# Optimization experiments

Measured on AMD Instinct MI355X. Metric: run time of the kernel, lower is better.

The kernel has to match this reference:

```python
"""Hybrid bidirectional encoder trunk (DEPTH=2 interleaved layers), applied to two request groups with the same weights.

Layer i: h = RMSNorm(x); z = h @ w_in[i] (one combined input projection) whose columns are partitioned into
  [token-mixer group (3*MIX_WIDTH) | memory cross-attention queries (XATTN_WIDTH) | SiLU gate (BRANCH_WIDTH)].
  token mixer (i mod 2):
    0: gated short convolution  B * conv3_centred(C * u)   (depthwise, width 3, bidirectional)
    1: 2-D neighbourhood attention over the (ROWS, GRID_W) token grid, min(8, ROWS) x 16 clamped window,
       learned per-head bias over the 2-D offset
  memory branch: 4-head cross-attention into RMSNorm(mem) (256 memory tokens)
  y = concat(mixer_out, memory_out) * silu(gate); x = x + y @ w_out[i].
Final RMSNorm.
Inputs:  x_prompt (BATCH, SEQ, D_MODEL), x_sample (DEC_BATCH, DEC_SEQ, D_MODEL),
         mem_prompt (BATCH, N_MEM, D_MODEL), mem_sample (DEC_BATCH, N_MEM, D_MODEL), weights.
Outputs: (y_prompt (BATCH, SEQ, D_MODEL), y_sample (DEC_BATCH, DEC_SEQ, D_MODEL)).
"""
import jax, jax.numpy as jnp
from jax import lax
import numpy as np

D_MODEL = 1024
BATCH = 4
SEQ = 8192
DEPTH = 2
DEC_BATCH = 1
DEC_SEQ = 16384

GRID_W = 64
N_MEM = 256
MIX_WIDTH = 3 * D_MODEL // 2
XATTN_WIDTH = D_MODEL // 2
BRANCH_WIDTH = MIX_WIDTH + XATTN_WIDTH
IN_WIDTH = 3 * MIX_WIDTH + XATTN_WIDTH + BRANCH_WIDTH
NA_HEAD_DIM = 64
NA_HEADS = MIX_WIDTH // NA_HEAD_DIM
XATTN_HEADS = 4
XATTN_HEAD_DIM = XATTN_WIDTH // XATTN_HEADS
CONV_WIDTH = 3
NA_WIN_H = 8
NA_WIN_W = 16
NA_QBLOCK_W = 16
NA_KBLOCK_W = NA_QBLOCK_W + NA_WIN_W
N_CONV_LAYERS = (DEPTH + 1) // 2
N_NA_LAYERS = DEPTH // 2
RMS_EPS = 1e-6
NEG_INF = -1e30


def rms_norm(x, w):
    x32 = x.astype(jnp.float32)
    y = x32 * lax.rsqrt(jnp.mean(x32 * x32, axis=-1, keepdims=True) + RMS_EPS)
    return (y * w.astype(jnp.float32)).astype(x.dtype)


def short_conv_mixer(b_gate, c_gate, u, conv_w, conv_b):
    seq = u.shape[1]
    half = CONV_WIDTH // 2
    v = jnp.pad(c_gate * u, ((0, 0), (half, half), (0, 0)))
    conv = sum(v[:, j:j + seq] * conv_w[j] for j in range(CONV_WIDTH)) + conv_b
    return b_gate * conv


def _na_column_tables():
    n_cb = GRID_W // NA_QBLOCK_W
    qcol = np.arange(GRID_W).reshape(n_cb, NA_QBLOCK_W)
    kstart = np.clip(np.arange(n_cb) * NA_QBLOCK_W - NA_WIN_W // 2, 0, GRID_W - NA_KBLOCK_W)
    kcol = kstart[:, None] + np.arange(NA_KBLOCK_W)[None, :]
    cstart = np.clip(qcol - NA_WIN_W // 2, 0, GRID_W - NA_WIN_W)
    rel = kcol[:, None, :] - cstart[:, :, None]
    valid = (rel >= 0) & (rel < NA_WIN_W)
    dx = np.clip(kcol[:, None, :] - qcol[:, :, None] + NA_WIN_W - 1, 0, 2 * NA_WIN_W - 2)
    return kcol.astype(np.int32), valid, dx.astype(np.int32)


def neighborhood_attention(q, k, v, rpb):
    bsz, seq = q.shape[0], q.shape[1]
    rows = seq // GRID_W
    win_h = min(NA_WIN_H, rows)
    n_cb = GRID_W // NA_QBLOCK_W
    kcol_np, valid_np, dx_np = _na_column_tables()
    kcol = jnp.asarray(kcol_np)
    mask = jnp.asarray(valid_np)[:, :, None, :]
    dx = jnp.asarray(dx_np)
    scale = NA_HEAD_DIM ** -0.5
    kg = k.reshape(bsz, rows, GRID_W, NA_HEADS, NA_HEAD_DIM)
    vg = v.reshape(bsz, rows, GRID_W, NA_HEADS, NA_HEAD_DIM)
    q_rows = jnp.moveaxis(q.reshape(bsz, rows, GRID_W, NA_HEADS, NA_HEAD_DIM), 1, 0)
    q_rows = q_rows.reshape(rows, bsz, n_cb, NA_QBLOCK_W, NA_HEADS, NA_HEAD_DIM)

    def one_row(args):
        r, q_r = args
        r0 = jnp.clip(r - win_h // 2, 0, rows - win_h)
        k_r = lax.dynamic_slice_in_dim(kg, r0, win_h, axis=1)
        v_r = lax.dynamic_slice_in_dim(vg, r0, win_h, axis=1)
        k_b = k_r[:, :, kcol]
        v_b = v_r[:, :, kcol]
        s = jnp.einsum('bnihd,banjhd->bhniaj', q_r, k_b).astype(jnp.float32) * scale
        dy = r0 + jnp.arange(win_h) - r + NA_WIN_H - 1
        bias = rpb[:, dy[:, None, None, None], dx[None]]
        s = s + jnp.transpose(bias, (0, 2, 3, 1, 4)).astype(jnp.float32)
        s = jnp.where(mask, s, NEG_INF)
        p = jax.nn.softmax(s.reshape(s.shape[:4] + (-1,)), axis=-1).reshape(s.shape)
        o = jnp.einsum('bhniaj,banjhd->bnihd', p.astype(v_b.dtype), v_b)
        return o.reshape(bsz, GRID_W, NA_HEADS, NA_HEAD_DIM)

    out = lax.map(one_row, (jnp.arange(rows), q_rows))
    return jnp.moveaxis(out, 0, 1).reshape(bsz, seq, NA_HEADS * NA_HEAD_DIM)


def memory_attention(q, mem_k, mem_v):
    bsz, seq = q.shape[0], q.shape[1]
    s = jnp.einsum('bshd,bmhd->bhsm', q, mem_k).astype(jnp.float32) * (XATTN_HEAD_DIM ** -0.5)
    p = jax.nn.softmax(s, axis=-1)
    o = jnp.einsum('bhsm,bmhd->bshd', p.astype(mem_v.dtype), mem_v)
    return o.reshape(bsz, seq, XATTN_WIDTH)


def _trunk(x, mem, norm_w, w_in, w_out, mem_norm_w, w_mem_kv, conv_w, conv_b, na_rpb, final_norm_w):
    bsz, seq, _ = x.shape
    splits = [MIX_WIDTH, 2 * MIX_WIDTH, 3 * MIX_WIDTH, 3 * MIX_WIDTH + XATTN_WIDTH]
    for i in range(DEPTH):
        h = rms_norm(x, norm_w[i])
        z = h @ w_in[i]
        p0, p1, p2, q_mem, gate = jnp.split(z, splits, axis=-1)
        if i % 2 == 0:
            mix = short_conv_mixer(p0, p1, p2, conv_w[i // 2], conv_b[i // 2])
        else:
            hs = (bsz, seq, NA_HEADS, NA_HEAD_DIM)
            mix = neighborhood_attention(p0.reshape(hs), p1.reshape(hs), p2.reshape(hs), na_rpb[i // 2])
        mkv = rms_norm(mem, mem_norm_w[i]) @ w_mem_kv[i]
        mk, mv = jnp.split(mkv, 2, axis=-1)
        ms = (mem.shape[0], mem.shape[1], XATTN_HEADS, XATTN_HEAD_DIM)
        xo = memory_attention(q_mem.reshape(bsz, seq, XATTN_HEADS, XATTN_HEAD_DIM), mk.reshape(ms), mv.reshape(ms))
        y = jnp.concatenate([mix, xo], axis=-1) * jax.nn.silu(gate)
        x = x + y @ w_out[i]
    return rms_norm(x, final_norm_w)


def setup_inputs(seed: int = 0) -> dict:
    key = jax.random.key(seed)
    ks = jax.random.split(key, 13)
    f32 = jnp.float32

    def nrm(k, shape, s):
        return jax.random.normal(k, shape, f32) * s

    return {
        'x_prompt': nrm(ks[0], (BATCH, SEQ, D_MODEL), 1.0),
        'x_sample': nrm(ks[1], (DEC_BATCH, DEC_SEQ, D_MODEL), 1.0),
        'mem_prompt': nrm(ks[2], (BATCH, N_MEM, D_MODEL), 1.0),
        'mem_sample': nrm(ks[3], (DEC_BATCH, N_MEM, D_MODEL), 1.0),
        'norm_w': 1.0 + nrm(ks[4], (DEPTH, D_MODEL), 0.02),
        'w_in': nrm(ks[5], (DEPTH, D_MODEL, IN_WIDTH), D_MODEL ** -0.5),
        'w_out': nrm(ks[6], (DEPTH, BRANCH_WIDTH, D_MODEL), BRANCH_WIDTH ** -0.5),
        'mem_norm_w': 1.0 + nrm(ks[7], (DEPTH, D_MODEL), 0.02),
        'w_mem_kv': nrm(ks[8], (DEPTH, D_MODEL, 2 * XATTN_WIDTH), D_MODEL ** -0.5),
        'conv_w': nrm(ks[9], (N_CONV_LAYERS, CONV_WIDTH, MIX_WIDTH), CONV_WIDTH ** -0.5),
        'conv_b': nrm(ks[10], (N_CONV_LAYERS, MIX_WIDTH), 0.02),
        'na_rpb': nrm(ks[11], (N_NA_LAYERS, NA_HEADS, 2 * NA_WIN_H - 1, 2 * NA_WIN_W - 1), 0.1),
        'final_norm_w': 1.0 + nrm(ks[12], (D_MODEL,), 0.02),
    }


def reference(x_prompt, x_sample, mem_prompt, mem_sample, norm_w, w_in, w_out, mem_norm_w, w_mem_kv,
              conv_w, conv_b, na_rpb, final_norm_w):
    y_prompt = _trunk(x_prompt, mem_prompt, norm_w, w_in, w_out, mem_norm_w, w_mem_kv,
                      conv_w, conv_b, na_rpb, final_norm_w)
    y_sample = _trunk(x_sample, mem_sample, norm_w, w_in, w_out, mem_norm_w, w_mem_kv,
                      conv_w, conv_b, na_rpb, final_norm_w)
    return (y_prompt, y_sample)
```

## Files before the change

kernel.hip:

```cpp
#include <hip/hip_runtime.h>
#include <cstdio>
#include <cstdint>
namespace pg8 {
#define PG8_LAS __attribute__((address_space(3)))
typedef unsigned short bf16_t;
typedef short bf16x8 __attribute__((ext_vector_type(8)));
typedef float f32x4 __attribute__((ext_vector_type(4)));
typedef unsigned u32x4 __attribute__((ext_vector_type(4)));
constexpr int BM = 256, BK = 64, HALF = 128, HTB = HALF * BK * 2  , STAGE_BYTES = 8 * HTB, NXCD = 8, WGM = 8;

__host__ __device__ __forceinline__ int lds_byte(int r, int c) { const int st = (r >> 4) * 2 + (c >> 5), rr = r & 15, cc = c & 31, ob = rr * 64 + cc * 2; return st * 1024 + (ob ^ (((ob >> 9) & 1) << 5)); }
__host__ __device__ __forceinline__ void stage_rc(int b, int& R, int& C) { const int st = b / 1024, sb = b % 1024, swz = sb ^ (((sb >> 9) & 1) << 5); R = (st >> 1) * 16 + swz / 64; C = (st & 1) * 32 + (swz % 64) / 2; }
__host__ __device__ __forceinline__ int perm32(int rho) { const int n = rho >> 4, i = rho & 15; return 8 * (i >> 2) + 4 * n + (i & 3); }

struct Unit { int pm, pn; };
struct Gemm { const bf16_t* A; const bf16_t* Bt; int M, N, K; };

struct StaticOrder {
    int nM, nN, nwg, G, c;
    __host__ __device__ void init(int M, int N, int G_, int c_) { nM = M / BM; nN = N / BM; nwg = nM * nN; G = G_; c = c_; }
    __host__ __device__ bool next(int i, Unit& u) const {
        const long L = (long)i * G + c; if (L >= nwg) return false;
        int wgid = (int)L; { const int q = nwg / NXCD, r = nwg % NXCD, xcd = wgid % NXCD, off = wgid / NXCD; wgid = (xcd < r ? xcd * (q + 1) : r * (q + 1) + (xcd - r) * q) + off; }
        const int nig = WGM * nN, gid = wgid / nig, fm = gid * WGM, gsz = (nM - fm) < WGM ? (nM - fm) : WGM;
// ... 84 lines not shown
        }
        const int lane = fq * 16 + fr, wid = wr * 4 + wc, chl = 16 * wc + 4 * fq, ch0 = 64 * u.pn + chl;
        const f32x4 w0 = *(const f32x4*)(cw + ch0), w1 = *(const f32x4*)(cw + 1536 + ch0), w2 = *(const f32x4*)(cw + 3072 + ch0), bb = *(const f32x4*)(cb + ch0);
        PG8_LAS float* xb = (PG8_LAS float*)(xl + 16384);
        f32x4 v[2][4];
#pragma unroll
        for (int ai = 0; ai < 2; ++ai) {
#pragma unroll
            for (int m = 0; m < 4; ++m) v[ai][m] = acc[ai][0][m][1] * acc[ai][1][m][0];
            const int blk = 2 * ai + wr;
            if (fr == 0) *(PG8_LAS f32x4*)(xb + (blk * 2 + 0) * 64 + chl) = v[ai][0];
            if (fr == 15) *(PG8_LAS f32x4*)(xb + (blk * 2 + 1) * 64 + chl) = v[ai][3];
        }
        asm volatile("s_waitcnt lgkmcnt(0)" ::: "memory"); __builtin_amdgcn_s_barrier(); asm volatile("" ::: "memory");
        const f32x4 zero4 = (f32x4){0.f, 0.f, 0.f, 0.f};
#pragma unroll
        for (int ai = 0; ai < 2; ++ai) {
            const int blk = 2 * ai + wr;
            f32x4 vprev = zero4, vnext = zero4;
            if (blk > 0) vprev = *(const PG8_LAS f32x4*)(xb + ((blk - 1) * 2 + 1) * 64 + chl);
            if (blk < 3) vnext = *(const PG8_LAS f32x4*)(xb + ((blk + 1) * 2 + 0) * 64 + chl);
#pragma unroll
            for (int m = 0; m < 4; ++m) {
                const f32x4 vc = v[ai][m];
                const f32x4 upa = ror1(vc), upb = (m > 0) ? ror1(v[ai][m > 0 ? m - 1 : 0]) : vprev;
                const f32x4 dna = ror15(vc), dnb = (m < 3) ? ror15(v[ai][m < 3 ? m + 1 : 3]) : vnext;
                const f32x4 up = (fr > 0) ? upa : upb, dn = (fr < 15) ? dna : dnb;
                const f32x4 conv = w0 * up + w1 * vc + w2 * dn + bb;
                const f32x4 p0 = acc[ai][0][m][0], gt = acc[ai][1][m][1];
                f32x4 pg, yv;
#pragma unroll
                for (int e = 0; e < 4; ++e) { pg[e] = p0[e] * silu_f(gt[e]); yv[e] = pg[e] * conv[e]; }
                if ((blk == 0 && m == 0 && fr == 0) || (blk == 3 && m == 3 && fr == 15)) {
                    float* eb = EDGE + (size_t)u.pm * EDGE_TILE_FLOATS + (blk == 0 ? 0 : 3 * 1536) + ch0;
                    *(f32x4*)(eb) = pg; *(f32x4*)(eb + 1536) = vc; *(f32x4*)(eb + 3072) = yv;
                }
                const int row = wr * 64 + m * 16 + fr;
                typedef unsigned u32x2 __attribute__((ext_vector_type(2)));
                u32x2 pk; pk.x = cvt_pk_bf16(yv[0], yv[1]); pk.y = cvt_pk_bf16(yv[2], yv[3]);
                *(PG8_LAS u32x2*)(xl + row * 128 + (((chl >> 2) ^ (row & 15)) << 3)) = pk;
            }
            asm volatile("s_waitcnt lgkmcnt(0)" ::: "memory"); __builtin_amdgcn_s_barrier(); asm volatile("" ::: "memory");
#pragma unroll
            for (int i = 0; i < 2; ++i) {
                const int idx = i * 512 + wid * 64 + lane, row = idx >> 3, c8 = idx & 7;
                u32x4 ov = *(const PG8_LAS u32x4*)(xl + row * 128 + (((2 * c8) ^ (row & 14)) << 3));
                if (row & 1) ov = (u32x4){ov.z, ov.w, ov.x, ov.y};
                *(u32x4*)(Y + (size_t)(u.pm * BM + ai * HALF + row) * 2048 + 64 * u.pn + c8 * 8) = ov;
            }
            if (ai == 0) { asm volatile("s_waitcnt lgkmcnt(0)" ::: "memory"); __builtin_amdgcn_s_barrier(); asm volatile("" ::: "memory"); }
        }
    }
};
struct EpiRes2 {
    static constexpr bool PERM = false, AFTER_DRAIN = false;
    const float* b0; const float* b1; float* out; int split_pm;
    __device__ __forceinline__ void operator()(const f32x4 (&acc)[2][2][4][2], const Unit& u, int wr, int wc, int fr, int fq) const {
        const int row0 = u.pm * BM + wr * 64 + fr, col0 = u.pn * BM + wc * 32 + 4 * fq;
        const float* bsel = (u.pm < split_pm) ? b0 + (size_t)row0 * 1024 : b1 + (size_t)(row0 - split_pm * BM) * 1024;
        float* osel = out + (size_t)row0 * 1024;
#pragma unroll
        for (int ai = 0; ai < 2; ++ai)
#pragma unroll
            for (int m = 0; m < 4; ++m) { const size_t off = (size_t)(ai * HALF + m * 16) * 1024 + col0;
#pragma unroll
                for (int bj = 0; bj < 2; ++bj)
#pragma unroll
                    for (int n = 0; n < 2; ++n) { const f32x4 bs = *(const f32x4*)(bsel + off + bj * HALF + n * 16); *(f32x4*)(osel + off + bj * HALF + n * 16) = bs + acc[ai][bj][m][n]; }
                if (m & 1) asm volatile("" ::: "memory"); }
    }
};
template <class Epi, class Sched, bool ALIGN_EPI = false, bool SP2 = false>
__device__ __forceinline__ void gemm_phase(PG8_LAS unsigned char* lds, const Gemm g, const Sched& S, const Epi& E, const int tid) {
    const int wid = __builtin_amdgcn_readfirstlane(tid >> 6), lane = tid & 63, wr = wid >> 2, wc = wid & 3, fr = lane & 15, fq = lane >> 4;
    const int K = g.K, nt = K / BK;
    unsigned voffA[2], voffB[2];
#pragma unroll
    for (int i = 0; i < 2; ++i) { int R, C; stage_rc(tid * 16 + i * 8192, R, C); const int Rb = Epi::PERM ? ((R & ~31) + perm32(R & 31)) : R;
        voffA[i] = (unsigned)(R * K + C) * 2u; voffB[i] = (unsigned)(Rb * K + C) * 2u; }
    const size_t kstep = (size_t)(BK * 2);
    const size_t hstep = (size_t)HALF * K * 2;
    const size_t tstep = 2 * hstep;
    const unsigned ldsw = (unsigned)wid * 1024u;
    const int aoff = lds_byte(wr * 64 + fr, fq * 8), boff = lds_byte(wc * 32 + fr, fq * 8);
#define PG8_SA(b, h) (((b) * 2 + (h)) * HTB)
#define PG8_SB(b, h) ((4 + (b) * 2 + (h)) * HTB)
#define PG8_STAGE(bufoff, gbase, voff) do { _Pragma("unroll") for (int _i = 0; _i < 2; ++_i) \
        __builtin_amdgcn_global_load_lds((const unsigned*)((const char*)(gbase) + (voff)[_i]), (PG8_LAS unsigned*)(lds + (bufoff) + ldsw + _i * 8192), 16, 0, 0); } while (0)
#define PG8_LDA(dst, b, h) do { _Pragma("unroll") for (int m = 0; m < 4; ++m) _Pragma("unroll") for (int k = 0; k < 2; ++k) dst[m][k] = *(const PG8_LAS bf16x8*)(lds + PG8_SA(b, h) + aoff + m * 2048 + k * 1024); } while (0)
#define PG8_LDB(dst, b, h) do { _Pragma("unroll") for (int n = 0; n < 2; ++n) _Pragma("unroll") for (int k = 0; k < 2; ++k) dst[n][k] = *(const PG8_LAS bf16x8*)(lds + PG8_SB(b, h) + boff + n * 2048 + k * 1024); } while (0)
#define PG8_MMA(ai, bj, At, Bt) do { __builtin_amdgcn_s_setprio(1); _Pragma("unroll") for (int m = 0; m < 4; ++m) _Pragma("unroll") for (int n = 0; n < 2; ++n) _Pragma("unroll") for (int k = 0; k < 2; ++k) \
        acc[ai][bj][m][n] = __builtin_amdgcn_mfma_f32_16x16x32_bf16(Bt[n][k], At[m][k], acc[ai][bj][m][n], 0, 0, 0); __builtin_amdgcn_s_setprio(0); } while (0)
#define PG8_WAIT_V(n) asm volatile("s_waitcnt vmcnt(" #n ")" ::: "memory")
#define PG8_WAIT_L(n) asm volatile("s_waitcnt lgkmcnt(" #n ")" ::: "memory")
#define PG8_BAR __builtin_amdgcn_s_barrier()
#define PG8_SCHED __builtin_amdgcn_sched_barrier(0)
    Unit cur, nxt; int ui = 0;
    if (!S.next(0, cur)) return;
    f32x4 acc[2][2][4][2];
#pragma unroll
    for (int a = 0; a < 2; ++a)
#pragma unroll
        for (int b = 0; b < 2; ++b)
#pragma unroll
            for (int m = 0; m < 4; ++m)
#pragma unroll
                for (int n = 0; n < 2; ++n) acc[a][b][m][n] = (f32x4){0.f, 0.f, 0.f, 0.f};
    bf16x8 At[4][2], B0[2][2], B1[2][2];
    const char* cA = (const char*)g.A + (size_t)cur.pm * tstep; const char* cB = (const char*)g.Bt + (size_t)cur.pn * tstep;
    S.a_ready(cur);
    if constexpr (SP2) {
        PG8_STAGE(PG8_SB(0, 0), cB, voffB); PG8_STAGE(PG8_SB(0, 1), cB + hstep, voffB); PG8_STAGE(PG8_SA(0, 0), cA, voffA); PG8_STAGE(PG8_SA(0, 1), cA + hstep, voffA);
        if (wr == 1) PG8_BAR;
        PG8_WAIT_V(2); PG8_BAR;
        PG8_STAGE(PG8_SB(1, 0), cB + kstep, voffB); PG8_STAGE(PG8_SA(1, 0), cA + kstep, voffA); PG8_STAGE(PG8_SB(1, 1), cB + hstep + kstep, voffB);
        PG8_WAIT_V(6); PG8_BAR;
    } else {
        PG8_STAGE(PG8_SB(0, 0), cB, voffB); PG8_STAGE(PG8_SA(0, 0), cA, voffA); PG8_STAGE(PG8_SB(0, 1), cB + hstep, voffB); PG8_STAGE(PG8_SA(0, 1), cA + hstep, voffA);
        if (wr == 1) PG8_BAR;
        PG8_WAIT_V(4); PG8_BAR;
        PG8_STAGE(PG8_SB(1, 0), cB + kstep, voffB); PG8_STAGE(PG8_SA(1, 0), cA + kstep, voffA); PG8_STAGE(PG8_SB(1, 1), cB + hstep + kstep, voffB);
// ... 462 lines not shown
            }
        }
    LAS float* lsc = (LAS float*)(lds + XSCR_OFF + wid * 128);
    if (hh == 0) lsc[r32] = lsum;
    asm volatile("s_waitcnt lgkmcnt(0)" ::: "memory");
    LAS bf16* stg = (LAS bf16*)(lds + wid * 8192);
#pragma unroll
    for (int r = 0; r < 16; ++r) {
        const int q = crow(r, hh); const float rl = 1.0f / lsc[q];
#pragma unroll
        for (int db = 0; db < 4; ++db) stg[q * 128 + db * 32 + r32] = (bf16)f2bf(o[db][r] * rl);
    }
    asm volatile("s_waitcnt lgkmcnt(0)" ::: "memory");
#pragma unroll
    for (int i = 0; i < 8; ++i) {
        const int idx = i * 64 + lane, row = idx >> 4, ch = idx & 15;
        const u32x4 ov = *(const LAS u32x4*)(stg + row * 128 + ch * 8);
        const size_t grow = (size_t)(row0 + wid * 32 + row);
        const u32x4 gv = *(const GAS u32x4*)(gsrc + grow * gld + ch * 8);
        u32x4 w;
#pragma unroll
        for (int j = 0; j < 4; ++j) w[j] = pk2(bflo(ov[j]) * silu(bflo(gv[j])), bfhi(ov[j]) * silu(bfhi(gv[j])));
        *(GAS u32x4*)(yd + grow * yld + ch * 8) = w;
    }
    __syncthreads();
}
}

__device__ __forceinline__ void phase_img(const bf16* MKV, unsigned char* KIMG, unsigned char* VTIMG, int gt, int NGT) {
    for (int it = gt; it < 40 * 4096; it += NGT) {
        const int img = it >> 12, key = (it >> 4) & 255, c = it & 15, ls = img >> 2, h = img & 3;
        const v4u v = *(const GAS v4u*)(MKV + ((size_t)ls * 256 + key) * DM + h * 128 + c * 8);
        *(GAS v4u*)(KIMG + (size_t)img * 65536 + key * 256 + ((c ^ (key & 15)) << 4)) = v;
    }
    for (int it = gt; it < 40 * 4096; it += NGT) {
        const int img = it >> 12, d = (it >> 5) & 127, c = it & 31, ls = img >> 2, h = img & 3;
        const bf16* vsrc = MKV + (size_t)ls * 256 * DM + 512 + h * 128 + d;
        unsigned short e[8];
#pragma unroll
        for (int j = 0; j < 8; ++j) { const int p = c * 8 + j, key = (p & ~15) + xa::pos2key16(p & 15); e[j] = vsrc[(size_t)key * DM]; }
        v4u v; v.x = e[0] | ((unsigned)e[1] << 16); v.y = e[2] | ((unsigned)e[3] << 16); v.z = e[4] | ((unsigned)e[5] << 16); v.w = e[6] | ((unsigned)e[7] << 16);
        *(GAS v4u*)(VTIMG + (size_t)img * 65536 + d * 512 + ((((c & 15) ^ (d & 15)) | (c & 16)) << 4)) = v;
    }
}
namespace na {
typedef short bf16x8 __attribute__((ext_vector_type(8)));
typedef short s16x4 __attribute__((ext_vector_type(4)));
typedef float f32x4 __attribute__((ext_vector_type(4)));
typedef unsigned u32x4 __attribute__((ext_vector_type(4)));
constexpr int V_OFF = 61440, RPB_OFF = RING_BYTES + 2048, STG_OFF = RING_BYTES + 4096;
constexpr float LOG2E = 1.4426950408889634f, QS = 0.125f * LOG2E;
__device__ __forceinline__ int clampi(int v, int lo, int hi) { return v < lo ? lo : (v > hi ? hi : v); }
__device__ __forceinline__ s16x4 vtr(unsigned addr) { return __builtin_bit_cast(s16x4, __builtin_amdgcn_ds_read_tr16_b64_v4i16((LAS s16x4*)addr)); }

__device__ __forceinline__ void na_unit(LAS unsigned char* lds, const bf16* z, bf16* y, const float* rpb_h, int seqstart, int rows, int band, int cb, int h, int tid) {
    const int lane = tid & 63, wid = __builtin_amdgcn_readfirstlane(tid >> 6), l16 = lane & 15, g = lane >> 4;
    const int r = band * 8 + wid;
    const int lo = clampi(band * 8 - 4, 0, rows - 15), r0 = clampi(r - 4, 0, rows - 8), kstart = clampi(16 * cb - 8, 0, 32);
    if (tid < 465) ((LAS float*)(lds + RPB_OFF))[tid] = rpb_h[tid] * LOG2E;
    { const int half = wid >> 2, key8 = lane >> 3, cp = lane & 7;
      const bf16* zb = z + (size_t)(seqstart + lo * 64 + kstart) * INW + (half ? ZV : ZK) + h * 64;
#pragma unroll
      for (int j = 0; j < 15; ++j) {
          const int pp = (wid & 3) * 15 + j, a15 = pp >> 2, key = (pp & 3) * 8 + key8, sw = key >> 1;
          const int c = half ? ((((cp >> 1) ^ (sw & 3)) << 1) | (cp & 1)) : (cp ^ (sw & 7));
          __builtin_amdgcn_global_load_lds((const GAS unsigned*)(zb + (size_t)(a15 * 64 + key) * INW + c * 8), (LAS unsigned*)(lds + half * V_OFF + pp * 1024), 16, 0, 0);
      } }
    const size_t qtok = (size_t)(seqstart + r * 64 + cb * 16 + l16);
    const bf16x8 qf0 = *(const GAS bf16x8*)(z + qtok * INW + ZQ + h * 64 + g * 8), qf1 = *(const GAS bf16x8*)(z + qtok * INW + ZQ + h * 64 + 32 + g * 8);
    const int qcol = cb * 16 + l16, cs = clampi(qcol - 8, 0, 48), dyb = r0 - r + 7;
    int dxo[8]; bool vld[8];
#pragma unroll
    for (int e = 0; e < 8; ++e) { const int kcol = kstart + 16 * (e >> 2) + 4 * g + (e & 3); vld[e] = (kcol >= cs) && (kcol < cs + 16); dxo[e] = clampi(kcol - qcol + 15, 0, 30); }
    asm volatile("s_waitcnt vmcnt(0)" ::: "memory");
    __syncthreads();
    const int slot0 = r0 - lo;
    f32x4 s[8][2];
#pragma unroll
    for (int a = 0; a < 8; ++a)
#pragma unroll
        for (int cbk = 0; cbk < 2; ++cbk) {
            const int key = 16 * cbk + l16, sw = (key >> 1) & 7;
            LAS unsigned char* kb = lds + (slot0 + a) * 4096 + key * 128;
            const bf16x8 a0 = *(const LAS bf16x8*)(kb + ((g ^ sw) << 4)), a1 = *(const LAS bf16x8*)(kb + (((4 + g) ^ sw) << 4));
            f32x4 acc = (f32x4){0.f, 0.f, 0.f, 0.f};
            acc = __builtin_amdgcn_mfma_f32_16x16x32_bf16(a0, qf0, acc, 0, 0, 0);
            acc = __builtin_amdgcn_mfma_f32_16x16x32_bf16(a1, qf1, acc, 0, 0, 0);
            s[a][cbk] = acc;
        }
    const LAS float* rp = (const LAS float*)(lds + RPB_OFF);
    float m = -INFINITY;
#pragma unroll
    for (int a = 0; a < 8; ++a)
#pragma unroll
        for (int e = 0; e < 8; ++e) {
            float t = s[a][e >> 2][e & 3] * QS + rp[(a + dyb) * 31 + dxo[e]];
            t = vld[e] ? t : -INFINITY;
            s[a][e >> 2][e & 3] = t; m = fmaxf(m, t);
        }
    m = fmaxf(m, __shfl_xor(m, 16)); m = fmaxf(m, __shfl_xor(m, 32));
    float lsum = 0.f;
#pragma unroll
    for (int a = 0; a < 8; ++a)
#pragma unroll
        for (int e = 0; e < 8; ++e) { const float p = __builtin_amdgcn_exp2f(s[a][e >> 2][e & 3] - m); s[a][e >> 2][e & 3] = p; lsum += p; }
    lsum += __shfl_xor(lsum, 16); lsum += __shfl_xor(lsum, 32);
    f32x4 o[4];
#pragma unroll
    for (int db = 0; db < 4; ++db) o[db] = (f32x4){0.f, 0.f, 0.f, 0.f};
    const int qq = l16 >> 2, pq = l16 & 3, klo = 4 * g + qq;
    const unsigned vlane = (unsigned)(uintptr_t)(lds + V_OFF) + klo * 128 + 8 * pq;
    const int vsw = (klo >> 1) & 3;
#pragma unroll
    for (int a = 0; a < 8; ++a) {
        u32x4 pw; pw[0] = xa::cvtpk(s[a][0][0], s[a][0][1]); pw[1] = xa::cvtpk(s[a][0][2], s[a][0][3]); pw[2] = xa::cvtpk(s[a][1][0], s[a][1][1]); pw[3] = xa::cvtpk(s[a][1][2], s[a][1][3]);
        const bf16x8 pa = __builtin_bit_cast(bf16x8, pw);
        const unsigned vb = vlane + (slot0 + a) * 4096;
#pragma unroll
        for (int db = 0; db < 4; ++db) {
            const s16x4 vl = vtr(vb + ((db ^ vsw) << 5)), vh = vtr(vb + 2048 + ((db ^ vsw) << 5));
            const bf16x8 b = (bf16x8){vl[0], vl[1], vl[2], vl[3], vh[0], vh[1], vh[2], vh[3]};
            o[db] = __builtin_amdgcn_mfma_f32_16x16x32_bf16(pa, b, o[db], 0, 0, 0);
        }
    }
    float rl[4];
#pragma unroll
    for (int i = 0; i < 4; ++i) rl[i] = 1.0f / __shfl(lsum, 4 * g + i);
    LAS bf16* stg = (LAS bf16*)(lds + STG_OFF + wid * 2048);
#pragma unroll
    for (int db = 0; db < 4; ++db)
#pragma unroll
        for (int i = 0; i < 4; ++i) stg[(4 * g + i) * 64 + 16 * db + l16] = (bf16)f2bf(o[db][i] * rl[i]);
    asm volatile("s_waitcnt lgkmcnt(0)" ::: "memory");
#pragma unroll
    for (int i2 = 0; i2 < 2; ++i2) {
        const int idx = i2 * 64 + lane, q = idx >> 3, ch = idx & 7;
        const u32x4 ov = *(const LAS u32x4*)(stg + q * 64 + ch * 8);
        const size_t tok = (size_t)(seqstart + r * 64 + cb * 16 + q);
        const u32x4 gv = *(const GAS u32x4*)(z + tok * INW + ZG + h * 64 + ch * 8);
        u32x4 w;
#pragma unroll
        for (int j = 0; j < 4; ++j) w[j] = pk2(bflo(ov[j]) * silu(bflo(gv[j])), bfhi(ov[j]) * silu(bfhi(gv[j])));
        *(GAS u32x4*)(y + tok * BRW + h * 64 + ch * 8) = w;
    }
    __syncthreads();
}
}
struct Args { const float* in[13]; float* out; unsigned char* ws; int ph_lo, ph_hi; };
__global__ void __launch_bounds__(NWAVES * 64, 2) fwd_kernel(Args args) {
    extern __shared__ __attribute__((aligned(16))) unsigned char lds_raw[];
    LAS unsigned char* lds = (LAS unsigned char*)lds_raw;
    volatile LAS unsigned* MISC = (volatile LAS unsigned*)(lds + MISC_OFF);
#define KARG(off) karg64<(off)>()
#define LOAD_PTRS() Ptrs P; do { unsigned char* ws_ = (unsigned char*)(GAS unsigned char*)KARG(112); \
    P.xp = (const float*)(const GAS float*)KARG(0); P.xs = (const float*)(const GAS float*)KARG(8); P.memp = (const float*)(const GAS float*)KARG(16); P.mems = (const float*)(const GAS float*)KARG(24); P.norm_w = (const float*)(const GAS float*)KARG(32); \
    P.w_in = (const float*)(const GAS float*)KARG(40); P.w_out = (const float*)(const GAS float*)KARG(48); P.mem_norm_w = (const float*)(const GAS float*)KARG(56); P.w_mem_kv = (const float*)(const GAS float*)KARG(64); P.conv_w = (const float*)(const GAS float*)KARG(72); \
    P.conv_b = (const float*)(const GAS float*)KARG(80); P.na_rpb = (const float*)(const GAS float*)KARG(88); P.final_norm_w = (const float*)(const GAS float*)KARG(96); P.out = (float*)(GAS float*)KARG(104); \
    P.W1T = (bf16*)(ws_ + WS_W1T); P.W2T = (bf16*)(ws_ + WS_W2T); P.WKVT = (bf16*)(ws_ + WS_WKVT); P.MEMN = (bf16*)(ws_ + WS_MEMN); P.MKV = (bf16*)(ws_ + WS_MKV); \
    P.HB = (bf16*)(ws_ + WS_HB); P.Y = (bf16*)(ws_ + WS_Y); P.Z = (bf16*)(ws_ + WS_Z); P.KIMG = ws_ + WS_KIMG; P.VTIMG = ws_ + WS_VTIMG; P.YF = (bf16*)(ws_ + WS_YF); P.ZX = (bf16*)(ws_ + WS_ZX); P.EDGE = (float*)(ws_ + WS_EDGE); } while (0)
    for (int u = threadIdx.x; u < (LDS_BYTES - LDSCTL_OFF) / 4; u += NWAVES * 64) ((LAS unsigned*)(lds + LDSCTL_OFF))[u] = 0u;
    __syncthreads();
    const int lo = args.ph_lo, hi = args.ph_hi;
    if (hi - lo > 1) (void)xcd_barrier_post((unsigned*)((gu32*)((GAS unsigned char*)KARG(112) + WS_CTL) + CW_BAR), MISC + 8);

    for (int ph = lo; ph < hi; ++ph) {
        int tid = threadIdx.x; asm volatile("" : "+v"(tid));
        int bx = blockIdx.x; asm volatile("" : "+s"(bx));
        int G = gridDim.x; asm volatile("" : "+s"(G));
        const int lane = tid & 63, wave = __builtin_amdgcn_readfirstlane(tid >> 6);
        const int vcu = (G % 8 == 0) ? (bx % 8) * (G / 8) + bx / 8 : bx;
        const int gw = vcu * NWAVES + wave, NGW = G * NWAVES;
        const int gt = vcu * (NWAVES * 64) + tid, NGT = G * NWAVES * 64;
        LOAD_PTRS();
        if (ph == PH_PREP) {
            phase_prep(P, lds, gw, NGW, wave, lane);
        } else if (ph == PH_MKV) {
            for (int l = 0; l < 2; ++l) {
                pg8::Gemm g{P.MEMN + (size_t)l * MEMROWS * DM, P.WKVT + (size_t)l * DM * DM, MEMROWS, DM, DM};
                pg8::StaticOrder S; S.init(MEMROWS, DM, G, (bx + 128 * l) % G);
                pg8::EpiBf16<0> E{P.MKV + (size_t)l * MEMROWS * DM, DM, nullptr, 0, 0, 1.f};
                pg8::gemm_phase<pg8::EpiBf16<0>, pg8::StaticOrder, true, true>(lds + RING_OFF, g, S, E, tid);
            }
        } else if (ph == PH_IMG) {
            phase_img(P.MKV, P.KIMG, P.VTIMG, gt, NGT);
        } else if (ph == PH_G1_0) {
            pg8::Gemm g{P.HB, P.W1T, TOK, INW, DM};
            pg8::StaticOrder S; S.init(TOK, INW, G, bx);
            pg8::EpiConv E{P.YF, P.ZX, P.EDGE, P.conv_w, P.conv_b, lds + XL_OFF};
            pg8::gemm_phase<pg8::EpiConv, pg8::StaticOrder, true, true>(lds + RING_OFF, g, S, E, tid);
        } else if (ph == PH_MIX_0) {
            phase_edgefix(P, gt, NGT);
            for (int u = vcu; u < (TOK / 256) * XH; u += G) {
                const int pm = u >> 2, h = u & 3, grow = pm * 256, seq = (grow < 32768) ? (grow >> 13) : 4, img = seq * 4 + h;
                xa::xattn_unit(lds, P.ZX + h * 128, 1024, P.ZX + 512 + h * 128, 1024, P.YF + MIXW + h * 128, BRW, grow, P.KIMG + (size_t)img * 65536, P.VTIMG + (size_t)img * 65536, tid);
            }
        } else if (ph == PH_G2_0) {
            pg8::Gemm g{P.YF, P.W2T, TOK, DM, BRW};
            pg8::StaticOrder S; S.init(TOK, DM, G, bx);
            pg8::EpiRes2 E{P.xp, P.xs, P.out, 128};
            pg8::gemm_phase<pg8::EpiRes2, pg8::StaticOrder, true, true>(lds + RING_OFF, g, S, E, tid);
        } else if (ph == PH_NORM_0) {
            for (int m = gw; m < TOK; m += NGW) rms_row_to_bf16(P.out + (size_t)m * DM, P.norm_w + DM, P.HB + (size_t)m * DM, lane);
        } else if (ph == PH_NORM_1) {
            for (int m = gw; m < TOK; m += NGW) rms_row_to_f32(P.out + (size_t)m * DM, P.final_norm_w, P.out + (size_t)m * DM, lane);
        } else {
            const int r = ph - PH_L1, chunk = r / 3, kind = r % 3;
            if (kind == 0) {
                pg8::Gemm g{P.HB + (size_t)chunk * CH * DM, P.W1T + (size_t)INW * DM, CH, INW, DM};
                pg8::StaticOrder S; S.init(CH, INW, G, bx);
                pg8::EpiBf16<0> E{P.Z, INW, nullptr, 0, 0, 1.f};
                pg8::gemm_phase<pg8::EpiBf16<0>, pg8::StaticOrder, true, true>(lds + RING_OFF, g, S, E, tid);
            } else if (kind == 1) {
                const int seqlen = (chunk == 2) ? 16384 : 8192, rows = seqlen / 64, bps = rows / 8;
                for (int u = vcu; u < 32 * NAH * 4; u += G) {
                    const int cb = u & 3, h = (u >> 2) % NAH, b32 = (u >> 2) / NAH;
                    na::na_unit(lds, P.Z, P.Y, P.na_rpb + h * 465, (b32 / bps) * seqlen, rows, b32 % bps, cb, h, tid);
                }
                for (int u = vcu; u < (CH / 256) * XH; u += G) {
                    const int pm = u >> 2, h = u & 3, grow = chunk * CH + pm * 256, seq = (grow < 32768) ? (grow >> 13) : 4, img = (5 + seq) * 4 + h;
                    xa::xattn_unit(lds, P.Z + ZQM + h * 128, INW, P.Z + ZG + MIXW + h * 128, INW, P.Y + MIXW + h * 128, BRW, pm * 256, P.KIMG + (size_t)img * 65536, P.VTIMG + (size_t)img * 65536, tid);
                }
            } else {
                pg8::Gemm g{P.Y, P.W2T + (size_t)DM * BRW, CH, DM, BRW};
                pg8::StaticOrder S; S.init(CH, DM, G, bx);
                pg8::EpiResF32 E{P.out + (size_t)chunk * CH * DM, P.out + (size_t)chunk * CH * DM, DM};
                pg8::gemm_phase<pg8::EpiResF32, pg8::StaticOrder, true, true>(lds + RING_OFF, g, S, E, tid);
            }
        }
        if (ph + 1 < hi) { XcdBarrier bar; bar.bar = (unsigned*)((gu32*)((GAS unsigned char*)KARG(112) + WS_CTL) + CW_BAR); bar.x = xb_xcc_id(); bar.st = MISC + 8; xcd_barrier(bar); }
    }
}

extern "C" void kernel_launch(void* const* d_in, const int* in_sizes, int n_in, void* d_out, int out_size, void* d_ws, size_t ws_size, hipStream_t stream) {
    static int grid = 0;
    if (grid == 0) {
        if (n_in != 13 || out_size != TOK * DM || ws_size < WS_END) { fprintf(stderr, "kernel_launch: unexpected shapes (n_in %d out %d ws %zu)\n", n_in, out_size, ws_size); grid = -1; return; }
        int dev = 0, cus = 0, per_cu = 0;
        if (hipGetDevice(&dev) != hipSuccess || hipDeviceGetAttribute(&cus, hipDeviceAttributeMultiprocessorCount, dev) != hipSuccess) { grid = -1; return; }
        if (hipFuncSetAttribute((const void*)fwd_kernel, hipFuncAttributeMaxDynamicSharedMemorySize, LDS_BYTES) != hipSuccess) { fprintf(stderr, "kernel_launch: hipFuncSetAttribute failed\n"); grid = -1; return; }
        if (hipOccupancyMaxActiveBlocksPerMultiprocessor(&per_cu, (const void*)fwd_kernel, NWAVES * 64, LDS_BYTES) != hipSuccess || per_cu < 1) { fprintf(stderr, "kernel_launch: occupancy query says %d\n", per_cu); per_cu = 1; }
        (void)hipGetLastError();
        grid = cus;
    }
    if (grid < 0) return;
    (void)hipMemsetAsync((char*)d_ws + WS_CTL, 0, CTL_ZERO_BYTES, stream);
    Args a{};
    for (int i = 0; i < 13; ++i) a.in[i] = (const float*)d_in[i];
    a.out = (float*)d_out; a.ws = (unsigned char*)d_ws;
#if defined(PROBE_MODE)
    for (int ph = 0; ph < NPHASE; ++ph) {
        int reps = 1; const int r = ph - PH_L1, kind = r % 3;
        if (PROBE_MODE == 2 && ph == PH_G1_0) reps = PROBE_REPS;
        if (PROBE_MODE == 3 && ph == PH_MIX_0) reps = PROBE_REPS;
        if (PROBE_MODE == 4 && ph >= PH_L1 && ph < PH_NORM_1 && kind == 1) reps = PROBE_REPS;
        if (PROBE_MODE == 5 && ph == PH_G2_0) reps = PROBE_REPS;
        if (PROBE_MODE == 6 && (ph == PH_PREP || ph == PH_NORM_0)) reps = PROBE_REPS;
        if (PROBE_MODE == 7 && (ph == PH_MKV || ph == PH_IMG)) reps = PROBE_REPS;
        if (PROBE_MODE == 8 && ph >= PH_L1 && ph < PH_NORM_1 && kind == 0) reps = PROBE_REPS;
        for (int i = 0; i < reps; ++i) { a.ph_lo = ph; a.ph_hi = ph + 1; hipLaunchKernelGGL(fwd_kernel, dim3(grid), dim3(NWAVES * 64), LDS_BYTES, stream, a); }
    }
#elif MK_ONE_LAUNCH
    a.ph_lo = 0; a.ph_hi = NPHASE;
    hipLaunchKernelGGL(fwd_kernel, dim3(grid), dim3(NWAVES * 64), LDS_BYTES, stream, a);
#else
    for (int ph = 0; ph < NPHASE; ++ph) { a.ph_lo = ph; a.ph_hi = ph + 1;
        hipLaunchKernelGGL(fwd_kernel, dim3(grid), dim3(NWAVES * 64), LDS_BYTES, stream, a); }
#endif
}
```

Measured before the change: 2.562 ms.

## Pipeline neighbourhood-attention K/V staging across units, XCD-aware ordering, wider residual stores

The neighbourhood-attention phase becomes a persistent loop that prefetches the next unit's K and V tiles into LDS while the current unit finishes its softmax and PV work, replacing the per-unit load-then-sync pattern. Units are reordered so each XCD handles a fixed subset of heads, which should improve L2 reuse of K/V. The gate load is also hoisted before the wait. Separately, the residual-add GEMM epilogue uses DPP lane rotation so each lane writes 32 contiguous bytes across paired rows, and the second-layer output projection switches to that epilogue. The changes add barriers and register pressure, and the new schedule depends on the grid size being a multiple of 8.

```diff
diff --git a/kernel.hip b/kernel.hip
--- a/kernel.hip
+++ b/kernel.hip
@@ -160,11 +160,13 @@
         }
     }
 };
+__device__ __forceinline__ f32x4 ror8(f32x4 v) { return (f32x4){dpp_f<0x128>(v[0]), dpp_f<0x128>(v[1]), dpp_f<0x128>(v[2]), dpp_f<0x128>(v[3])}; }
 struct EpiRes2 {
     static constexpr bool PERM = false, AFTER_DRAIN = false;
     const float* b0; const float* b1; float* out; int split_pm;
     __device__ __forceinline__ void operator()(const f32x4 (&acc)[2][2][4][2], const Unit& u, int wr, int wc, int fr, int fq) const {
-        const int row0 = u.pm * BM + wr * 64 + fr, col0 = u.pn * BM + wc * 32 + 4 * fq;
+        const bool hi = fr >= 8; const int r8 = fr & 7;
+        const int row0 = u.pm * BM + wr * 64 + r8, col0 = u.pn * BM + wc * 32 + 4 * fq + (hi ? 16 : 0);
         const float* bsel = (u.pm < split_pm) ? b0 + (size_t)row0 * 1024 : b1 + (size_t)(row0 - split_pm * BM) * 1024;
         float* osel = out + (size_t)row0 * 1024;
 #pragma unroll
@@ -172,9 +174,11 @@
 #pragma unroll
             for (int m = 0; m < 4; ++m) { const size_t off = (size_t)(ai * HALF + m * 16) * 1024 + col0;
 #pragma unroll
-                for (int bj = 0; bj < 2; ++bj)
-#pragma unroll
-                    for (int n = 0; n < 2; ++n) { const f32x4 bs = *(const f32x4*)(bsel + off + bj * HALF + n * 16); *(f32x4*)(osel + off + bj * HALF + n * 16) = bs + acc[ai][bj][m][n]; }
+                for (int bj = 0; bj < 2; ++bj) {
+                    const f32x4 a0 = acc[ai][bj][m][0], a1 = acc[ai][bj][m][1], x = ror8(a1), y = ror8(a0);
+                    const f32x4 d1 = hi ? x : a0, d2 = hi ? a1 : y;
+                    const f32x4 r1 = *(const f32x4*)(bsel + off + bj * HALF), r2 = *(const f32x4*)(bsel + off + bj * HALF + 8 * 1024);
+                    *(f32x4*)(osel + off + bj * HALF) = r1 + d1; *(f32x4*)(osel + off + bj * HALF + 8 * 1024) = r2 + d2; }
                 if (m & 1) asm volatile("" ::: "memory"); }
     }
 };
@@ -743,99 +747,134 @@
 constexpr float LOG2E = 1.4426950408889634f, QS = 0.125f * LOG2E;
 __device__ __forceinline__ int clampi(int v, int lo, int hi) { return v < lo ? lo : (v > hi ? hi : v); }
 __device__ __forceinline__ s16x4 vtr(unsigned addr) { return __builtin_bit_cast(s16x4, __builtin_amdgcn_ds_read_tr16_b64_v4i16((LAS s16x4*)addr)); }
-
-__device__ __forceinline__ void na_unit(LAS unsigned char* lds, const bf16* z, bf16* y, const float* rpb_h, int seqstart, int rows, int band, int cb, int h, int tid) {
+struct UnitDesc { int seqstart, rows, band, cb, h; };
+#define NA_BAR() do { asm volatile("s_waitcnt lgkmcnt(0)" ::: "memory"); __builtin_amdgcn_s_barrier(); asm volatile("" ::: "memory"); } while (0)
+
+__device__ __forceinline__ void stage_image(LAS unsigned char* lds, const bf16* z, const UnitDesc& d, int which, int wid, int lane) {
+    const int lo = clampi(d.band * 8 - 4, 0, d.rows - 15), kstart = clampi(16 * d.cb - 8, 0, 32);
+    const int key8 = lane >> 3, cp = lane & 7;
+    const bf16* zb = z + (size_t)(d.seqstart + lo * 64 + kstart) * INW + (which ? ZV : ZK) + d.h * 64;
+#pragma unroll
+    for (int j = 0; j < 8; ++j) {
+        const int pp = wid + 8 * j;
+        if (pp < 60) {
+            const int a15 = pp >> 2, key = (pp & 3) * 8 + key8, sw = key >> 1;
+            const int c = which ? ((((cp >> 1) ^ (sw & 3)) << 1) | (cp & 1)) : (cp ^ (sw & 7));
+            __builtin_amdgcn_global_load_lds((const GAS unsigned*)(zb + (size_t)(a15 * 64 + key) * INW + c * 8), (LAS unsigned*)(lds + which * V_OFF + pp * 1024), 16, 0, 0);
+        }
+    }
+}
+
+template <class Sched> __device__ __forceinline__ void na_phase(LAS unsigned char* lds, const bf16* z, bf16* y, const float* rpb, const Sched& S, int tid) {
     const int lane = tid & 63, wid = __builtin_amdgcn_readfirstlane(tid >> 6), l16 = lane & 15, g = lane >> 4;
-    const int r = band * 8 + wid;
-    const int lo = clampi(band * 8 - 4, 0, rows - 15), r0 = clampi(r - 4, 0, rows - 8), kstart = clampi(16 * cb - 8, 0, 32);
-    if (tid < 465) ((LAS float*)(lds + RPB_OFF))[tid] = rpb_h[tid] * LOG2E;
-    { const int half = wid >> 2, key8 = lane >> 3, cp = lane & 7;
-      const bf16* zb = z + (size_t)(seqstart + lo * 64 + kstart) * INW + (half ? ZV : ZK) + h * 64;
-#pragma unroll
-      for (int j = 0; j < 15; ++j) {
-          const int pp = (wid & 3) * 15 + j, a15 = pp >> 2, key = (pp & 3) * 8 + key8, sw = key >> 1;
-          const int c = half ? ((((cp >> 1) ^ (sw & 3)) << 1) | (cp & 1)) : (cp ^ (sw & 7));
-          __builtin_amdgcn_global_load_lds((const GAS unsigned*)(zb + (size_t)(a15 * 64 + key) * INW + c * 8), (LAS unsigned*)(lds + half * V_OFF + pp * 1024), 16, 0, 0);
-      } }
-    const size_t qtok = (size_t)(seqstart + r * 64 + cb * 16 + l16);
-    const bf16x8 qf0 = *(const GAS bf16x8*)(z + qtok * INW + ZQ + h * 64 + g * 8), qf1 = *(const GAS bf16x8*)(z + qtok * INW + ZQ + h * 64 + 32 + g * 8);
-    const int qcol = cb * 16 + l16, cs = clampi(qcol - 8, 0, 48), dyb = r0 - r + 7;
-    int dxo[8]; bool vld[8];
-#pragma unroll
-    for (int e = 0; e < 8; ++e) { const int kcol = kstart + 16 * (e >> 2) + 4 * g + (e & 3); vld[e] = (kcol >= cs) && (kcol < cs + 16); dxo[e] = clampi(kcol - qcol + 15, 0, 30); }
-    asm volatile("s_waitcnt vmcnt(0)" ::: "memory");
+    UnitDesc cur, nxt;
+    if (!S.next(0, cur)) return;
+    stage_image(lds, z, cur, 0, wid, lane); stage_image(lds, z, cur, 1, wid, lane);
+    for (int ui = 0;; ++ui) {
+        const bool has_next = S.next(ui + 1, nxt);
+        const int r = cur.band * 8 + wid, h = cur.h, cb = cur.cb, rows = cur.rows;
+        const int lo = clampi(cur.band * 8 - 4, 0, rows - 15), r0 = clampi(r - 4, 0, rows - 8), kstart = clampi(16 * cb - 8, 0, 32);
+        if (tid < 465) ((LAS float*)(lds + RPB_OFF))[tid] = rpb[h * 465 + tid] * LOG2E;
+        const size_t qtok = (size_t)(cur.seqstart + r * 64 + cb * 16 + l16);
+        const bf16x8 qf0 = *(const GAS bf16x8*)(z + qtok * INW + ZQ + h * 64 + g * 8), qf1 = *(const GAS bf16x8*)(z + qtok * INW + ZQ + h * 64 + 32 + g * 8);
+        u32x4 gv[2];
+#pragma unroll
+        for (int i2 = 0; i2 < 2; ++i2) { const int idx = i2 * 64 + lane, q = idx >> 3, ch = idx & 7;
+            gv[i2] = *(const GAS u32x4*)(z + (size_t)(cur.seqstart + r * 64 + cb * 16 + q) * INW + ZG + h * 64 + ch * 8); }
+        const int qcol = cb * 16 + l16, cs = clampi(qcol - 8, 0, 48), dyb = r0 - r + 7;
+        int dxo[8]; bool vld[8];
+#pragma unroll
+        for (int e = 0; e < 8; ++e) { const int kcol = kstart + 16 * (e >> 2) + 4 * g + (e & 3); vld[e] = (kcol >= cs) && (kcol < cs + 16); dxo[e] = clampi(kcol - qcol + 15, 0, 30); }
+        asm volatile("s_waitcnt vmcnt(0)" ::: "memory");
+        NA_BAR();
+        const int slot0 = r0 - lo;
+        f32x4 s[8][2];
+#pragma unroll
+        for (int a = 0; a < 8; ++a)
+#pragma unroll
+            for (int cbk = 0; cbk < 2; ++cbk) {
+                const int key = 16 * cbk + l16, sw = (key >> 1) & 7;
+                LAS unsigned char* kb = lds + (slot0 + a) * 4096 + key * 128;
+                const bf16x8 a0 = *(const LAS bf16x8*)(kb + ((g ^ sw) << 4)), a1 = *(const LAS bf16x8*)(kb + (((4 + g) ^ sw) << 4));
+                f32x4 acc = (f32x4){0.f, 0.f, 0.f, 0.f};
+                acc = __builtin_amdgcn_mfma_f32_16x16x32_bf16(a0, qf0, acc, 0, 0, 0);
+                acc = __builtin_amdgcn_mfma_f32_16x16x32_bf16(a1, qf1, acc, 0, 0, 0);
+                s[a][cbk] = acc;
+            }
+        NA_BAR();
+        if (has_next) stage_image(lds, z, nxt, 0, wid, lane);
+        const LAS float* rp = (const LAS float*)(lds + RPB_OFF);
+        float m = -INFINITY;
+#pragma unroll
+        for (int a = 0; a < 8; ++a)
+#pragma unroll
+            for (int e = 0; e < 8; ++e) {
+                float t = s[a][e >> 2][e & 3] * QS + rp[(a + dyb) * 31 + dxo[e]];
+                t = vld[e] ? t : -INFINITY;
+                s[a][e >> 2][e & 3] = t; m = fmaxf(m, t);
+            }
+        m = fmaxf(m, __shfl_xor(m, 16)); m = fmaxf(m, __shfl_xor(m, 32));
+        float lsum = 0.f;
+#pragma unroll
+        for (int a = 0; a < 8; ++a)
+#pragma unroll
+            for (int e = 0; e < 8; ++e) { const float p = __builtin_amdgcn_exp2f(s[a][e >> 2][e & 3] - m); s[a][e >> 2][e & 3] = p; lsum += p; }
+        lsum += __shfl_xor(lsum, 16); lsum += __shfl_xor(lsum, 32);
+        f32x4 o[4];
+#pragma unroll
+        for (int db = 0; db < 4; ++db) o[db] = (f32x4){0.f, 0.f, 0.f, 0.f};
+        const int qq = l16 >> 2, pq = l16 & 3, klo = 4 * g + qq;
+        const unsigned vlane = (unsigned)(uintptr_t)(lds + V_OFF) + klo * 128 + 8 * pq;
+        const int vsw = (klo >> 1) & 3;
+#pragma unroll
+        for (int a = 0; a < 8; ++a) {
+            u32x4 pw; pw[0] = xa::cvtpk(s[a][0][0], s[a][0][1]); pw[1] = xa::cvtpk(s[a][0][2], s[a][0][3]); pw[2] = xa::cvtpk(s[a][1][0], s[a][1][1]); pw[3] = xa::cvtpk(s[a][1][2], s[a][1][3]);
+            const bf16x8 pa = __builtin_bit_cast(bf16x8, pw);
+            const unsigned vb = vlane + (slot0 + a) * 4096;
+#pragma unroll
+            for (int db = 0; db < 4; ++db) {
+                const s16x4 vl = vtr(vb + ((db ^ vsw) << 5)), vh = vtr(vb + 2048 + ((db ^ vsw) << 5));
+                const bf16x8 b = (bf16x8){vl[0], vl[1], vl[2], vl[3], vh[0], vh[1], vh[2], vh[3]};
+                o[db] = __builtin_amdgcn_mfma_f32_16x16x32_bf16(pa, b, o[db], 0, 0, 0);
+            }
+        }
+        NA_BAR();
+        if (has_next) stage_image(lds, z, nxt, 1, wid, lane);
+        float rl[4];
+#pragma unroll
+        for (int i = 0; i < 4; ++i) rl[i] = 1.0f / __shfl(lsum, 4 * g + i);
+        LAS bf16* stg = (LAS bf16*)(lds + STG_OFF + wid * 2048);
+#pragma unroll
+        for (int db = 0; db < 4; ++db)
+#pragma unroll
+            for (int i = 0; i < 4; ++i) stg[(4 * g + i) * 64 + 16 * db + l16] = (bf16)f2bf(o[db][i] * rl[i]);
+        asm volatile("s_waitcnt lgkmcnt(0)" ::: "memory");
+#pragma unroll
+        for (int i2 = 0; i2 < 2; ++i2) {
+            const int idx = i2 * 64 + lane, q = idx >> 3, ch = idx & 7;
+            const u32x4 ov = *(const LAS u32x4*)(stg + q * 64 + ch * 8);
+            const size_t tok = (size_t)(cur.seqstart + r * 64 + cb * 16 + q);
+            u32x4 w;
+#pragma unroll
+            for (int j = 0; j < 4; ++j) w[j] = pk2(bflo(ov[j]) * silu(bflo(gv[i2][j])), bfhi(ov[j]) * silu(bfhi(gv[i2][j])));
+            *(GAS u32x4*)(y + tok * BRW + h * 64 + ch * 8) = w;
+        }
+        if (!has_next) break;
+        cur = nxt;
+    }
     __syncthreads();
-    const int slot0 = r0 - lo;
-    f32x4 s[8][2];
-#pragma unroll
-    for (int a = 0; a < 8; ++a)
-#pragma unroll
-        for (int cbk = 0; cbk < 2; ++cbk) {
-            const int key = 16 * cbk + l16, sw = (key >> 1) & 7;
-            LAS unsigned char* kb = lds + (slot0 + a) * 4096 + key * 128;
-            const bf16x8 a0 = *(const LAS bf16x8*)(kb + ((g ^ sw) << 4)), a1 = *(const LAS bf16x8*)(kb + (((4 + g) ^ sw) << 4));
-            f32x4 acc = (f32x4){0.f, 0.f, 0.f, 0.f};
-            acc = __builtin_amdgcn_mfma_f32_16x16x32_bf16(a0, qf0, acc, 0, 0, 0);
-            acc = __builtin_amdgcn_mfma_f32_16x16x32_bf16(a1, qf1, acc, 0, 0, 0);
-            s[a][cbk] = acc;
-        }
-    const LAS float* rp = (const LAS float*)(lds + RPB_OFF);
-    float m = -INFINITY;
-#pragma unroll
-    for (int a = 0; a < 8; ++a)
-#pragma unroll
-        for (int e = 0; e < 8; ++e) {
-            float t = s[a][e >> 2][e & 3] * QS + rp[(a + dyb) * 31 + dxo[e]];
-            t = vld[e] ? t : -INFINITY;
-            s[a][e >> 2][e & 3] = t; m = fmaxf(m, t);
-        }
-    m = fmaxf(m, __shfl_xor(m, 16)); m = fmaxf(m, __shfl_xor(m, 32));
-    float lsum = 0.f;
-#pragma unroll
-    for (int a = 0; a < 8; ++a)
-#pragma unroll
-        for (int e = 0; e < 8; ++e) { const float p = __builtin_amdgcn_exp2f(s[a][e >> 2][e & 3] - m); s[a][e >> 2][e & 3] = p; lsum += p; }
-    lsum += __shfl_xor(lsum, 16); lsum += __shfl_xor(lsum, 32);
-    f32x4 o[4];
-#pragma unroll
-    for (int db = 0; db < 4; ++db) o[db] = (f32x4){0.f, 0.f, 0.f, 0.f};
-    const int qq = l16 >> 2, pq = l16 & 3, klo = 4 * g + qq;
-    const unsigned vlane = (unsigned)(uintptr_t)(lds + V_OFF) + klo * 128 + 8 * pq;
-    const int vsw = (klo >> 1) & 3;
-#pragma unroll
-    for (int a = 0; a < 8; ++a) {
-        u32x4 pw; pw[0] = xa::cvtpk(s[a][0][0], s[a][0][1]); pw[1] = xa::cvtpk(s[a][0][2], s[a][0][3]); pw[2] = xa::cvtpk(s[a][1][0], s[a][1][1]); pw[3] = xa::cvtpk(s[a][1][2], s[a][1][3]);
-        const bf16x8 pa = __builtin_bit_cast(bf16x8, pw);
-        const unsigned vb = vlane + (slot0 + a) * 4096;
-#pragma unroll
-        for (int db = 0; db < 4; ++db) {
-            const s16x4 vl = vtr(vb + ((db ^ vsw) << 5)), vh = vtr(vb + 2048 + ((db ^ vsw) << 5));
-            const bf16x8 b = (bf16x8){vl[0], vl[1], vl[2], vl[3], vh[0], vh[1], vh[2], vh[3]};
-            o[db] = __builtin_amdgcn_mfma_f32_16x16x32_bf16(pa, b, o[db], 0, 0, 0);
-        }
-    }
-    float rl[4];
-#pragma unroll
-    for (int i = 0; i < 4; ++i) rl[i] = 1.0f / __shfl(lsum, 4 * g + i);
-    LAS bf16* stg = (LAS bf16*)(lds + STG_OFF + wid * 2048);
-#pragma unroll
-    for (int db = 0; db < 4; ++db)
-#pragma unroll
-        for (int i = 0; i < 4; ++i) stg[(4 * g + i) * 64 + 16 * db + l16] = (bf16)f2bf(o[db][i] * rl[i]);
-    asm volatile("s_waitcnt lgkmcnt(0)" ::: "memory");
-#pragma unroll
-    for (int i2 = 0; i2 < 2; ++i2) {
-        const int idx = i2 * 64 + lane, q = idx >> 3, ch = idx & 7;
-        const u32x4 ov = *(const LAS u32x4*)(stg + q * 64 + ch * 8);
-        const size_t tok = (size_t)(seqstart + r * 64 + cb * 16 + q);
-        const u32x4 gv = *(const GAS u32x4*)(z + tok * INW + ZG + h * 64 + ch * 8);
-        u32x4 w;
-#pragma unroll
-        for (int j = 0; j < 4; ++j) w[j] = pk2(bflo(ov[j]) * silu(bflo(gv[j])), bfhi(ov[j]) * silu(bfhi(gv[j])));
-        *(GAS u32x4*)(y + tok * BRW + h * 64 + ch * 8) = w;
-    }
-    __syncthreads();
-}
+}
+#undef NA_BAR
+struct XcdOrder {
+    int G, vcu, seqlen;
+    __device__ __forceinline__ bool next(int i, UnitDesc& d) const {
+        const int rows = seqlen / 64, bps = rows / 8;
+        int b32, h, cb;
+        if (G % 8 == 0 && G >= 8) { const int per = G / 8, x = vcu / per, j = vcu % per, e = i * per + j; if (e >= 384) return false; b32 = e / 12; const int rem = e % 12; h = 3 * x + (rem >> 2); cb = rem & 3; }
+        else { const int u = i * G + vcu; if (u >= 3072) return false; cb = u & 3; h = (u >> 2) % NAH; b32 = (u >> 2) / NAH; }
+        d.seqstart = (b32 / bps) * seqlen; d.rows = rows; d.band = b32 % bps; d.cb = cb; d.h = h; return true;
+    }
+};
 }
 struct Args { const float* in[13]; float* out; unsigned char* ws; int ph_lo, ph_hi; };
 __global__ void __launch_bounds__(NWAVES * 64, 2) fwd_kernel(Args args) {
@@ -902,11 +941,7 @@
                 pg8::EpiBf16<0> E{P.Z, INW, nullptr, 0, 0, 1.f};
                 pg8::gemm_phase<pg8::EpiBf16<0>, pg8::StaticOrder, true, true>(lds + RING_OFF, g, S, E, tid);
             } else if (kind == 1) {
-                const int seqlen = (chunk == 2) ? 16384 : 8192, rows = seqlen / 64, bps = rows / 8;
-                for (int u = vcu; u < 32 * NAH * 4; u += G) {
-                    const int cb = u & 3, h = (u >> 2) % NAH, b32 = (u >> 2) / NAH;
-                    na::na_unit(lds, P.Z, P.Y, P.na_rpb + h * 465, (b32 / bps) * seqlen, rows, b32 % bps, cb, h, tid);
-                }
+                { na::XcdOrder S{G, vcu, (chunk == 2) ? 16384 : 8192}; na::na_phase(lds, P.Z, P.Y, P.na_rpb, S, tid); }
                 for (int u = vcu; u < (CH / 256) * XH; u += G) {
                     const int pm = u >> 2, h = u & 3, grow = chunk * CH + pm * 256, seq = (grow < 32768) ? (grow >> 13) : 4, img = (5 + seq) * 4 + h;
                     xa::xattn_unit(lds, P.Z + ZQM + h * 128, INW, P.Z + ZG + MIXW + h * 128, INW, P.Y + MIXW + h * 128, BRW, pm * 256, P.KIMG + (size_t)img * 65536, P.VTIMG + (size_t)img * 65536, tid);
@@ -914,8 +949,8 @@
             } else {
                 pg8::Gemm g{P.Y, P.W2T + (size_t)DM * BRW, CH, DM, BRW};
                 pg8::StaticOrder S; S.init(CH, DM, G, bx);
-                pg8::EpiResF32 E{P.out + (size_t)chunk * CH * DM, P.out + (size_t)chunk * CH * DM, DM};
-                pg8::gemm_phase<pg8::EpiResF32, pg8::StaticOrder, true, true>(lds + RING_OFF, g, S, E, tid);
+                pg8::EpiRes2 E{P.out + (size_t)chunk * CH * DM, P.out + (size_t)chunk * CH * DM, P.out + (size_t)chunk * CH * DM, 1 << 20};
+                pg8::gemm_phase<pg8::EpiRes2, pg8::StaticOrder, true, true>(lds + RING_OFF, g, S, E, tid);
             }
         }
         if (ph + 1 < hi) { XcdBarrier bar; bar.bar = (unsigned*)((gu32*)((GAS unsigned char*)KARG(112) + WS_CTL) + CW_BAR); bar.x = xb_xcc_id(); bar.st = MISC + 8; xcd_barrier(bar); }
```

Measured after the change: 2.463 ms. 3.9% less time.
